# Performance work log

Hardware: AMD Instinct MI355X
Metric: run time of the kernel (lower is better)

## Reference

```python
import jax, jax.numpy as jnp
from jax import lax

D_MODEL = 2048
BATCH = 2
SEQ = 4096
DEPTH = 2
DEC_BATCH = 32
DEC_SEQ = 32
PAST_LEN = 2048

CHUNK = 64
N_MIXERS = 2
N_A_LAYERS = (DEPTH + 1) // 2
N_B_LAYERS = DEPTH // 2
HGRN_HEADS = 16
HGRN_DK = D_MODEL // HGRN_HEADS
HGRN_DV = D_MODEL // HGRN_HEADS
HGRN_QW = HGRN_HEADS * HGRN_DK
HGRN_VW = HGRN_HEADS * HGRN_DV
ATT_HEADS = 16
ATT_HEAD_DIM = D_MODEL // ATT_HEADS
N_PREV_CHUNKS = 8
BAND = N_PREV_CHUNKS * CHUNK
MAX_BACK = 2 * CHUNK
REL_ROWS = MAX_BACK + CHUNK
D_FF = 5632
CONV_W = 3
EPS = 1e-6


def rms_norm(x, g):
    xf = x.astype(jnp.float32)
    y = xf * lax.rsqrt(jnp.mean(xf * xf, axis=-1, keepdims=True) + EPS)
    return (y * g.astype(jnp.float32)).astype(x.dtype)


def gla_scan(q, k, v, log_f, S0):
    B, L, H, _ = q.shape
    blk = min(CHUNK, L)
    nb = L // blk

    def to_blocks(t):
        return t.astype(jnp.float32).reshape(B, nb, blk, H, t.shape[-1]).transpose(1, 0, 3, 2, 4)

    causal = jnp.tril(jnp.ones((blk, blk), dtype=bool))

    def step(S, inp):
        qc, kc, vc, gc = inp
        b = jnp.cumsum(gc, axis=2)
        diff = b[:, :, :, None, :] - b[:, :, None, :, :]
        decay = jnp.exp(jnp.where(causal[:, :, None], diff, -jnp.inf))
        scores = jnp.einsum('bhtsk,bhsk->bhts', qc[:, :, :, None, :] * decay, kc)
        o = (jnp.einsum('bhts,bhsv->bhtv', scores, vc)
             + jnp.einsum('bhtk,bhkv->bhtv', qc * jnp.exp(b), S))
        b_end = b[:, :, -1:, :]
        S = (jnp.exp(b_end[:, :, 0, :])[..., None] * S
             + jnp.einsum('bhsk,bhsv->bhkv', kc * jnp.exp(b_end - b), vc))
        return S, o

    S, o = lax.scan(step, S0.astype(jnp.float32), (to_blocks(q), to_blocks(k), to_blocks(v), to_blocks(log_f)))
    o = o.transpose(1, 0, 3, 2, 4).reshape(B, L, H, v.shape[-1])
    return o.astype(q.dtype), S.astype(S0.dtype)


def hgrn2_mixer(h, S0, w_in, lb, norm_o, w_o):
    B, L, _ = h.shape
    proj = h @ w_in
    q = proj[..., :HGRN_QW].reshape(B, L, HGRN_HEADS, HGRN_DK)
    fz = proj[..., HGRN_QW:2 * HGRN_QW].reshape(B, L, HGRN_HEADS, HGRN_DK).astype(jnp.float32)
    iv = proj[..., 2 * HGRN_QW:2 * HGRN_QW + HGRN_VW].reshape(B, L, HGRN_HEADS, HGRN_DV)
    g = proj[..., 2 * HGRN_QW + HGRN_VW:].reshape(B, L, HGRN_HEADS, HGRN_DV)
    lbh = lb.reshape(HGRN_HEADS, HGRN_DK)
    log_f = jnp.log(lbh + (1.0 - lbh) * jax.nn.sigmoid(fz))
    k = (1.0 - lbh) * jax.nn.sigmoid(-fz)
    o, S = gla_scan(q, k, iv, log_f, S0)
    o = rms_norm(o, norm_o) * jax.nn.silu(g)
    return o.reshape(B, L, HGRN_VW) @ w_o, S


def attn_project(h, w_qkv, q_norm, k_norm):
    B, L, _ = h.shape
    proj = h @ w_qkv
    q = proj[..., :D_MODEL].reshape(B, L, ATT_HEADS, ATT_HEAD_DIM)
    k = proj[..., D_MODEL:2 * D_MODEL].reshape(B, L, ATT_HEADS, ATT_HEAD_DIM)
    v = proj[..., 2 * D_MODEL:].reshape(B, L, ATT_HEADS, ATT_HEAD_DIM)
    return rms_norm(q, q_norm), rms_norm(k, k_norm), v


def band_attend(q, k, v, q_pos, k_pos, rel_bias):
    s = jnp.einsum('bnqhd,bnkhd->bnhqk', q, k).astype(jnp.float32) * (ATT_HEAD_DIM ** -0.5)
    rel = k_pos[:, None, :] - q_pos[:, :, None]
    idx = jnp.clip(rel, -MAX_BACK, CHUNK - 1) + MAX_BACK
    bias = jnp.transpose(rel_bias.astype(jnp.float32)[idx], (0, 3, 1, 2))
    q_chunk = (q_pos // CHUNK)[:, :, None]
    k_chunk = (k_pos // CHUNK)[:, None, :]
    valid = (k_pos[:, None, :] >= 0) & (k_chunk <= q_chunk) & (k_chunk >= q_chunk - N_PREV_CHUNKS)
    s = jnp.where(valid[None, :, None], s + bias[None], -jnp.inf)
    p = jax.nn.softmax(s, axis=-1).astype(v.dtype)
    return jnp.einsum('bnhqk,bnkhd->bnqhd', p, v)


def band_attn_prompt(h, w_qkv, q_norm, k_norm, rel_bias, w_o):
    B, L, _ = h.shape
    q, k, v = attn_project(h, w_qkv, q_norm, k_norm)
    nc = L // CHUNK
    pad = ((0, 0), (BAND, 0), (0, 0), (0, 0))
    idx = (jnp.arange(nc) * CHUNK)[:, None] + jnp.arange(BAND + CHUNK)[None, :]
    kb = jnp.pad(k, pad)[:, idx]
    vb = jnp.pad(v, pad)[:, idx]
    q_pos = jnp.arange(L).reshape(nc, CHUNK)
    o = band_attend(q.reshape(B, nc, CHUNK, ATT_HEADS, ATT_HEAD_DIM), kb, vb, q_pos, idx - BAND, rel_bias)
    keep = min(BAND, L)
    return o.reshape(B, L, D_MODEL) @ w_o, k[:, L - keep:], v[:, L - keep:]


def band_attn_sample(h, cache_k, cache_v, w_qkv, q_norm, k_norm, rel_bias, w_o):
    B, L, _ = h.shape
    q, k, v = attn_project(h, w_qkv, q_norm, k_norm)
    r = cache_k.shape[1]
    k_all = jnp.concatenate([cache_k.astype(k.dtype), k], axis=1)[:, None]
    v_all = jnp.concatenate([cache_v.astype(v.dtype), v], axis=1)[:, None]
    k_pos = jnp.arange(PAST_LEN - r, PAST_LEN + L)[None]
    q_pos = (PAST_LEN + jnp.arange(L))[None]
    o = band_attend(q[:, None], k_all, v_all, q_pos, k_pos, rel_bias)
    return o.reshape(B, L, D_MODEL) @ w_o, k, v


def conv_ffn(h, conv_state, w_in, conv_w, conv_b, w_down):
    L = h.shape[1]
    up = h @ w_in
    u = up[..., :D_FF]
    gate = up[..., D_FF:]
    u_ext = jnp.concatenate([conv_state.astype(u.dtype), u], axis=1)
    c = conv_b
    for j in range(CONV_W):
        c = c + u_ext[:, j:j + L] * conv_w[j]
    return (jax.nn.silu(c) * gate) @ w_down, u_ext[:, -(CONV_W - 1):]


def setup_inputs(seed: int = 0) -> dict:
    key = jax.random.key(seed)
    ks = jax.random.split(key, 24)

    def nrm(k, shape, scale):
        return jax.random.normal(k, shape, jnp.float32) * scale

    band_rows = min(BAND, PAST_LEN)
    return {
        "x_prompt": nrm(ks[0], (BATCH, SEQ, D_MODEL), 1.0),
        "x_sample": nrm(ks[1], (DEC_BATCH, DEC_SEQ, D_MODEL), 1.0),
        "state_a_S": nrm(ks[2], (N_A_LAYERS, DEC_BATCH, HGRN_HEADS, HGRN_DK, HGRN_DV), 0.5),
        "cache_b_k": nrm(ks[3], (N_B_LAYERS, DEC_BATCH, band_rows, ATT_HEADS, ATT_HEAD_DIM), 1.0),
        "cache_b_v": nrm(ks[4], (N_B_LAYERS, DEC_BATCH, band_rows, ATT_HEADS, ATT_HEAD_DIM), 1.0),
        "state_ffn_conv": nrm(ks[5], (DEPTH, DEC_BATCH, CONV_W - 1, D_FF), 1.0),
        "norm_mix": 1.0 + nrm(ks[6], (DEPTH, D_MODEL), 0.02),
        "norm_ffn": 1.0 + nrm(ks[7], (DEPTH, D_MODEL), 0.02),
        "a_w_in": nrm(ks[8], (N_A_LAYERS, D_MODEL, 2 * HGRN_QW + 2 * HGRN_VW), D_MODEL ** -0.5),
        "a_gamma_lb": nrm(ks[9], (DEPTH + 1, HGRN_QW), 1.0),
        "a_norm_o": 1.0 + nrm(ks[10], (N_A_LAYERS, HGRN_DV), 0.02),
        "a_w_o": nrm(ks[11], (N_A_LAYERS, HGRN_VW, D_MODEL), HGRN_VW ** -0.5),
        "b_w_qkv": nrm(ks[12], (N_B_LAYERS, D_MODEL, 3 * D_MODEL), D_MODEL ** -0.5),
        "b_q_norm": 1.0 + nrm(ks[13], (N_B_LAYERS, ATT_HEAD_DIM), 0.02),
        "b_k_norm": 1.0 + nrm(ks[14], (N_B_LAYERS, ATT_HEAD_DIM), 0.02),
        "b_rel_bias": nrm(ks[15], (N_B_LAYERS, REL_ROWS, ATT_HEADS), 0.1),
        "b_w_o": nrm(ks[16], (N_B_LAYERS, D_MODEL, D_MODEL), D_MODEL ** -0.5),
        "f_w_in": nrm(ks[17], (DEPTH, D_MODEL, 2 * D_FF), D_MODEL ** -0.5),
        "f_conv_w": nrm(ks[18], (DEPTH, CONV_W, D_FF), CONV_W ** -0.5),
        "f_conv_b": nrm(ks[19], (DEPTH, D_FF), 0.02),
        "f_w_down": nrm(ks[20], (DEPTH, D_FF, D_MODEL), D_FF ** -0.5),
    }


def reference(x_prompt, x_sample, state_a_S, cache_b_k, cache_b_v, state_ffn_conv,
              norm_mix, norm_ffn, a_w_in, a_gamma_lb, a_norm_o, a_w_o,
              b_w_qkv, b_q_norm, b_k_norm, b_rel_bias, b_w_o,
              f_w_in, f_conv_w, f_conv_b, f_w_down):
    lb_all = jnp.cumsum(jax.nn.softmax(a_gamma_lb.astype(jnp.float32), axis=0), axis=0)
    xp, xs = x_prompt, x_sample
    B = x_prompt.shape[0]
    a_Sp, a_Ss, b_kp, b_vp, b_ks, b_vs, f_cp, f_cs = [], [], [], [], [], [], [], []
    for i in range(DEPTH):
        j = i // N_MIXERS
        hp = rms_norm(xp, norm_mix[i])
        hs = rms_norm(xs, norm_mix[i])
        if i % N_MIXERS == 0:
            S_zero = jnp.zeros((B, HGRN_HEADS, HGRN_DK, HGRN_DV), jnp.float32)
            yp, Sp = hgrn2_mixer(hp, S_zero, a_w_in[j], lb_all[i], a_norm_o[j], a_w_o[j])
            ys, Ss = hgrn2_mixer(hs, state_a_S[j], a_w_in[j], lb_all[i], a_norm_o[j], a_w_o[j])
            a_Sp.append(Sp)
            a_Ss.append(Ss)
        else:
            yp, kp, vp = band_attn_prompt(hp, b_w_qkv[j], b_q_norm[j], b_k_norm[j], b_rel_bias[j], b_w_o[j])
            ys, ks_, vs_ = band_attn_sample(hs, cache_b_k[j], cache_b_v[j], b_w_qkv[j], b_q_norm[j],
                                            b_k_norm[j], b_rel_bias[j], b_w_o[j])
            b_kp.append(kp)
            b_vp.append(vp)
            b_ks.append(ks_)
            b_vs.append(vs_)
        xp = xp + yp
        xs = xs + ys
        conv_zero = jnp.zeros((B, CONV_W - 1, D_FF), xp.dtype)
        fp, cp = conv_ffn(rms_norm(xp, norm_ffn[i]), conv_zero, f_w_in[i], f_conv_w[i], f_conv_b[i], f_w_down[i])
        fs, cs = conv_ffn(rms_norm(xs, norm_ffn[i]), state_ffn_conv[i], f_w_in[i], f_conv_w[i], f_conv_b[i], f_w_down[i])
        xp = xp + fp
        xs = xs + fs
        f_cp.append(cp)
        f_cs.append(cs)
    return (xp, xs, jnp.stack(a_Sp), jnp.stack(a_Ss), jnp.stack(b_kp), jnp.stack(b_vp),
            jnp.stack(b_ks), jnp.stack(b_vs), jnp.stack(f_cp), jnp.stack(f_cs))
```

## Files before the change

kernel.hip:

```cpp
#include <hip/hip_runtime.h>
#include <hip/hip_cooperative_groups.h>
#include <cstdio>
#include <cstdint>
namespace cg = cooperative_groups;

#define DI __device__ __forceinline__
#define LAS __attribute__((address_space(3)))
#define GAS __attribute__((address_space(1)))
typedef unsigned short bf16;
typedef short bf16x8 __attribute__((ext_vector_type(8)));
typedef float f32x2 __attribute__((ext_vector_type(2)));
typedef float f32x4 __attribute__((ext_vector_type(4)));
typedef float f32x16 __attribute__((ext_vector_type(16)));
typedef unsigned u32x2 __attribute__((ext_vector_type(2)));
typedef unsigned u32x4 __attribute__((ext_vector_type(4)));
typedef __bf16 bf16x2_t __attribute__((ext_vector_type(2)));

#ifndef EN_MASK
#define EN_MASK 0xffffu
#endif
#ifndef REP_MASK
#define REP_MASK 0
#endif
#ifndef MK_N_LAUNCHES
// ... 41 lines not shown
DI float fsigmoid(float z) { return 1.f / (1.f + __expf(-z)); }
DI float fsilu(float z) { return z / (1.f + __expf(-z)); }
DI int crow(int reg, int h) { return (reg & 3) + 8 * (reg >> 2) + 4 * h; }
#define MFMA32(a, b, c) __builtin_amdgcn_mfma_f32_32x32x16_bf16((a), (b), (c), 0, 0, 0)

namespace pg8 {
constexpr int BM = 256, BK = 64, HALF = 128, HTB = HALF * BK * 2, STAGE_BYTES = 8 * HTB, NXCD = 8, WGM = 8;
DI int lds_byte(int r, int c) { const int st = (r >> 4) * 2 + (c >> 5), rr = r & 15, cc = c & 31, ob = rr * 64 + cc * 2; return st * 1024 + (ob ^ (((ob >> 9) & 1) << 5)); }
DI void stage_rc(int b, int& R, int& C) { const int st = b / 1024, sb = b % 1024, swz = sb ^ (((sb >> 9) & 1) << 5); R = (st >> 1) * 16 + swz / 64; C = (st & 1) * 32 + (swz % 64) / 2; }
DI int perm32(int rho) { const int n = rho >> 4, i = rho & 15; return 8 * (i >> 2) + 4 * n + (i & 3); }
struct Unit { int pm, pn, kb0, nkt, slice; };
struct Gemm { const bf16* A; const bf16* Bt; int M, N, K; };
struct StaticOrder {
    int nM, nN, nwg, G, c, tail, nblk, nitems;
    DI void init(int M, int N, int K, int G_, int c_, int tail_) { tail = tail_; nM = tail ? TP / BM : M / BM; nN = N / BM; nwg = nM * nN; G = G_; c = c_; nblk = K / 128; nitems = nwg + (tail ? 256 : 0); }
    DI bool next(int i, Unit& u) const {
        const long L = (long)i * G + c; if (L >= nitems) return false;
        u.slice = -1; u.kb0 = 0; u.nkt = nblk * 2;
        if (L >= nwg) { const int j = (int)L - nwg, uu = j & 31; u.slice = j >> 5; u.pm = TP / BM + (uu >> 3); u.pn = uu & 7;
            const int base = nblk / 8, rem = nblk % 8; u.kb0 = u.slice * base + (u.slice < rem ? u.slice : rem); u.nkt = 2 * (base + (u.slice < rem ? 1 : 0)); return true; }
        int wgid = (int)L; { const int q = nwg / NXCD, r = nwg % NXCD, xcd = wgid % NXCD, off = wgid / NXCD; wgid = (xcd < r ? xcd * (q + 1) : r * (q + 1) + (xcd - r) * q) + off; }
        const int nig = WGM * nN, gid = wgid / nig, fm = gid * WGM, gsz = (nM - fm) < WGM ? (nM - fm) : WGM;
        u.pm = fm + ((wgid % nig) % gsz); u.pn = (wgid % nig) / gsz; return true;
    }
};

struct Epi {
    int mode;
    int ldo;
    bf16* ob;
    float* of; const float* resP; const float* resS;
    const float* lb; float* logf; unsigned char* wsb;
    float* part;
    DI bool perm() const { return mode != 2; }
    DI void operator()(const f32x4 (&acc)[2][2][4][2], const Unit& u, int wr, int wc, int fr, int fq) const {
        const int row0 = u.pm * BM + wr * 64 + fr;
        if (mode == 2 && u.slice >= 0) {
            const int col0 = u.pn * BM + wc * 32 + 4 * fq;
#pragma unroll
            for (int ai = 0; ai < 2; ++ai)
#pragma unroll
                for (int m = 0; m < 4; ++m) {
                    float* op = part + ((size_t)u.slice * TS + (row0 + ai * HALF + m * 16 - TP)) * D + col0;
#pragma unroll
                    for (int bj = 0; bj < 2; ++bj)
#pragma unroll
                        for (int n = 0; n < 2; ++n) *(f32x4*)(op + bj * HALF + n * 16) = acc[ai][bj][m][n];
                }
        } else if (mode == 2) {
            const int col0 = u.pn * BM + wc * 32 + 4 * fq;
#pragma unroll
            for (int ai = 0; ai < 2; ++ai) {
                f32x4 rr[4][2][2];
#pragma unroll
                for (int m = 0; m < 4; ++m) {
                    const int row = row0 + ai * HALF + m * 16;
                    const float* rp = (row < TP ? resP + (size_t)row * D : resS + (size_t)(row - TP) * D) + col0;
#pragma unroll
                    for (int bj = 0; bj < 2; ++bj)
#pragma unroll
                        for (int n = 0; n < 2; ++n) rr[m][bj][n] = *(const f32x4*)(rp + bj * HALF + n * 16);
                }
#pragma unroll
                for (int m = 0; m < 4; ++m) {
                    float* op = of + (size_t)(row0 + ai * HALF + m * 16) * D + col0;
#pragma unroll
                    for (int bj = 0; bj < 2; ++bj)
#pragma unroll
                        for (int n = 0; n < 2; ++n) *(f32x4*)(op + bj * HALF + n * 16) = rr[m][bj][n] + acc[ai][bj][m][n];
                }
            }
        } else if (mode == 1) {
            const int col0 = u.pn * BM + wc * 32 + 8 * fq;
#pragma unroll
            for (int ai = 0; ai < 2; ++ai)
#pragma unroll
                for (int m = 0; m < 4; ++m) {
                    bf16* op = ob + (size_t)(row0 + ai * HALF + m * 16) * ldo + col0;
#pragma unroll
                    for (int bj = 0; bj < 2; ++bj) { const f32x4 v0 = acc[ai][bj][m][0], v1 = acc[ai][bj][m][1];
                        u32x4 o; o.x = pk2(v0.x, v0.y); o.y = pk2(v0.z, v0.w); o.z = pk2(v1.x, v1.y); o.w = pk2(v1.z, v1.w);
                        *(u32x4*)(op + bj * HALF) = o; }
                }
        } else {
            const int type = u.pn >> 3, col0 = (u.pn & 7) * BM + wc * 32 + 8 * fq;
#pragma unroll
            for (int bj = 0; bj < 2; ++bj) {
                const int col = col0 + bj * HALF;
                f32x4 l0 = {0.f, 0.f, 0.f, 0.f}, l1 = l0;
                if (type == 1) { l0 = *(const f32x4*)(lb + col); l1 = *(const f32x4*)(lb + col + 4); }
#pragma unroll
                for (int ai = 0; ai < 2; ++ai)
#pragma unroll
                    for (int m = 0; m < 4; ++m) {
                        const size_t off = (size_t)(row0 + ai * HALF + m * 16) * D + col;
                        f32x4 v0 = acc[ai][bj][m][0], v1 = acc[ai][bj][m][1];
                        if (type == 1) {
#pragma unroll
                            for (int e = 0; e < 4; ++e) { v0[e] = __logf(l0[e] + (1.f - l0[e]) * fsigmoid(v0[e])); v1[e] = __logf(l1[e] + (1.f - l1[e]) * fsigmoid(v1[e])); }
                            *(f32x4*)(logf + off) = v0; *(f32x4*)(logf + off + 4) = v1;
                        } else {
                            if (type == 3) {
#pragma unroll
                                for (int e = 0; e < 4; ++e) { v0[e] = fsilu(v0[e]); v1[e] = fsilu(v1[e]); }
// ... 83 lines not shown
        for (int a = 0; a < 2; ++a)
#pragma unroll
            for (int b = 0; b < 2; ++b)
#pragma unroll
                for (int m = 0; m < 4; ++m)
#pragma unroll
                    for (int n = 0; n < 2; ++n) acc[a][b][m][n] = (f32x4){0.f, 0.f, 0.f, 0.f};
        cur = nxt; cA = nA; cB = nB; ++ui;
    }
    PG8_WAIT_V(0);
    if (wr == 0) PG8_BAR;
    PG8_BAR;
#undef PG8_SA
#undef PG8_SB
#undef PG8_STAGE
#undef PG8_LDA
#undef PG8_LDB
#undef PG8_MMA
#undef PG8_WAIT_V
#undef PG8_WAIT_L
#undef PG8_BAR
#undef PG8_SCHED
}
}

struct Frame {
    Params p; LAS unsigned char* lds; int tid, lane, wave, G, bid;
    bf16 *WinA, *WoA, *Wqkv, *WoB, *Fin0, *Fin1, *Fdn0, *Fdn1;
    float* LB; bf16 *HB, *QB;
    float* LOGF; bf16 *VB, *SG; float *OI, *LOCAL, *DEC;
    bf16 *QKV, *KN, *KS, *VT, *VTS, *UP, *ACT;
};

DI void transpose_item(const float* __restrict__ W, int K, int N, bf16* __restrict__ WT, LAS float* scr, int item, int lane) {
    const int nblk = N / 64, kb = item / nblk, nb = item % nblk, k0 = 64 * kb, n0 = 64 * nb;
    const int lr = lane >> 4, lc = (lane & 15) * 4;
    f32x4 v[16];
    const float* src = W + (size_t)(k0 + lr) * N + n0 + lc;
#pragma unroll
    for (int i = 0; i < 16; ++i) v[i] = *(const f32x4*)(src + (size_t)(4 * i) * N);
#pragma unroll
    for (int i = 0; i < 16; ++i) { LAS float* d = scr + (4 * i + lr) * 65 + lc; d[0] = v[i].x; d[1] = v[i].y; d[2] = v[i].z; d[3] = v[i].w; }
    asm volatile("s_waitcnt lgkmcnt(0)" ::: "memory");
    const int c = lane & 7;
#pragma unroll
    for (int j = 0; j < 8; ++j) { const int n = (lane >> 3) + 8 * j; const LAS float* s = scr + (8 * c) * 65 + n;
        u32x4 o; o.x = pk2(s[0 * 65], s[1 * 65]); o.y = pk2(s[2 * 65], s[3 * 65]); o.z = pk2(s[4 * 65], s[5 * 65]); o.w = pk2(s[6 * 65], s[7 * 65]);
        *(u32x4*)(WT + (size_t)(n0 + n) * K + k0 + 8 * c) = o; }
    asm volatile("s_waitcnt lgkmcnt(0)" ::: "memory");
}
DI void rms_row(const float* __restrict__ xrow, const float* __restrict__ g, bf16* __restrict__ orow, int lane, const float* __restrict__ part, float* __restrict__ xdst) {
    const f32x4* xr = (const f32x4*)xrow + lane; const f32x4* gr = (const f32x4*)g + lane;
    f32x4 v[8]; float s = 0.f;
#pragma unroll
    for (int j = 0; j < 8; ++j) v[j] = xr[64 * j];
    if (part) {
#pragma unroll
        for (int sl = 0; sl < 8; ++sl) { const f32x4* pr = (const f32x4*)(part + (size_t)sl * TS * D) + lane;
#pragma unroll
            for (int j = 0; j < 8; ++j) v[j] += pr[64 * j]; }
#pragma unroll
        for (int j = 0; j < 8; ++j) ((f32x4*)xdst + lane)[64 * j] = v[j];
    }
#pragma unroll
    for (int j = 0; j < 8; ++j) s += (v[j].x * v[j].x + v[j].y * v[j].y) + (v[j].z * v[j].z + v[j].w * v[j].w);
    const float rstd = rsqrtf(wave_sum(s) * (1.f / D) + EPS);
    u32x2* o8 = (u32x2*)orow + lane;
#pragma unroll
    for (int j = 0; j < 8; ++j) { const f32x4 gg = gr[64 * j]; u32x2 o; o.x = pk2(v[j].x * rstd * gg.x, v[j].y * rstd * gg.y); o.y = pk2(v[j].z * rstd * gg.z, v[j].w * rstd * gg.w); o8[64 * j] = o; }
}
DI void rms_phase(Frame& F, const float* srcP, const float* srcS, const float* g, const float* part, float* xs) {
    const int gw = F.bid * NWAVES + F.wave, NGW = F.G * NWAVES;
    for (int m = gw; m < T; m += NGW) {
        if (m < TP) rms_row(srcP + (size_t)m * D, g, F.HB + (size_t)m * D, F.lane, nullptr, nullptr);
        else rms_row(srcS + (size_t)(m - TP) * D, g, F.HB + (size_t)m * D, F.lane, part ? part + (size_t)(m - TP) * D : nullptr, xs + (size_t)(m - TP) * D);
    }
}
DI void fin_phase(Frame& F, float* xs, const float* part) {
    const int gt = F.bid * NTHR + F.tid, NGT = F.G * NTHR;
    for (int it = gt; it < TS * D / 4; it += NGT) {
        f32x4 v = ((const f32x4*)xs)[it];
#pragma unroll
        for (int sl = 0; sl < 8; ++sl) v += ((const f32x4*)(part + (size_t)sl * TS * D))[it];
        ((f32x4*)xs)[it] = v;
    }
}
DI void p0_phase(Frame& F) {
    const Params& p = F.p;
    LAS float* scr = (LAS float*)(F.lds + F.wave * 16640);
    const int gw = F.bid * NWAVES + F.wave, NGW = F.G * NWAVES;
    constexpr int I_WINA = (D / 64) * (NWIN / 64), I_WO = (D / 64) * (D / 64), I_QKV = (D / 64) * (NQKV / 64), I_FIN = (D / 64) * (NUP / 64), I_FDN = (FF / 64) * (D / 64);
    constexpr int NITEMS = I_WINA + 2 * I_WO + I_QKV + 2 * I_FIN + 2 * I_FDN;
    for (int it = gw; it < NITEMS; it += NGW) {
        int r = it;
        if (r < I_WINA) { transpose_item(p.a_w_in, D, NWIN, F.WinA, scr, r, F.lane); continue; } r -= I_WINA;
        if (r < I_WO) { transpose_item(p.a_w_o, D, D, F.WoA, scr, r, F.lane); continue; } r -= I_WO;
        if (r < I_QKV) { transpose_item(p.b_w_qkv, D, NQKV, F.Wqkv, scr, r, F.lane); continue; } r -= I_QKV;
        if (r < I_WO) { transpose_item(p.b_w_o, D, D, F.WoB, scr, r, F.lane); continue; } r -= I_WO;
        if (r < I_FIN) { transpose_item(p.f_w_in, D, NUP, F.Fin0, scr, r, F.lane); continue; } r -= I_FIN;
        if (r < I_FIN) { transpose_item(p.f_w_in + (size_t)D * NUP, D, NUP, F.Fin1, scr, r, F.lane); continue; } r -= I_FIN;
        if (r < I_FDN) { transpose_item(p.f_w_down, FF, D, F.Fdn0, scr, r, F.lane); continue; } r -= I_FDN;
        transpose_item(p.f_w_down + (size_t)FF * D, FF, D, F.Fdn1, scr, r, F.lane);
    }
    for (int c = F.bid * NTHR + F.tid; c < D; c += F.G * NTHR) {
        const float g0 = p.a_gamma[c], g1 = p.a_gamma[D + c], g2 = p.a_gamma[2 * D + c];
        const float mx = fmaxf(g0, fmaxf(g1, g2));
        const float e0 = __expf(g0 - mx), e1 = __expf(g1 - mx), e2 = __expf(g2 - mx);
        F.LB[c] = e0 / (e0 + e1 + e2);
    }
    rms_phase(F, p.x_prompt, p.x_sample, p.norm_mix, nullptr, nullptr);
}

constexpr int GLA_UNITS = 2048 + 512;
constexpr int QT_STRIDE = 136, TT_STRIDE = 72;
constexpr int L_BCUM = 0, L_QT = 32768, L_KT = L_QT + 64 * QT_STRIDE * 2, L_KHT = L_KT + 64 * QT_STRIDE * 2, L_VT = L_KHT + 128 * TT_STRIDE * 2, L_PM = L_VT + 128 * TT_STRIDE * 2, L_GLA_END = L_PM + 64 * TT_STRIDE * 2;
static_assert(L_GLA_END <= LDS_BYTES, "gla lds");

DI f32x16 mma_lds(const LAS bf16* A, int astride, int arow0, const LAS bf16* B, int bstride, int brow0, int nks, int lane) {
    f32x16 acc; for (int i = 0; i < 16; ++i) acc[i] = 0.f;
    const int r = lane & 31, hf = lane >> 5;
    const LAS bf16* ap = A + (arow0 + r) * astride + 8 * hf; const LAS bf16* bp = B + (brow0 + r) * bstride + 8 * hf;
    for (int ks = 0; ks < nks; ++ks) { const bf16x8 a = *(const LAS bf16x8*)(ap + 16 * ks), b = *(const LAS bf16x8*)(bp + 16 * ks); acc = MFMA32(a, b, acc); }
    return acc;
}

template <int BLK>
DI void gla_a_unit(Frame& F, int u, int row0, int h) {
    LAS float* bcum = (LAS float*)(F.lds + L_BCUM);
    LAS bf16* qt = (LAS bf16*)(F.lds + L_QT); LAS bf16* kt = (LAS bf16*)(F.lds + L_KT); LAS bf16* khT = (LAS bf16*)(F.lds + L_KHT);
    LAS bf16* vT = (LAS bf16*)(F.lds + L_VT); LAS bf16* Pm = (LAS bf16*)(F.lds + L_PM);
    const int tid = F.tid, lane = F.lane, w = F.wave;
    const size_t hoff = (size_t)h * HD;
    constexpr int SEG = BLK / 4;
// ... 129 lines not shown
    __syncthreads();
    {
        constexpr int TPR = NTHR / BLK;
        constexpr int CPT = 128 / TPR;
        const int t = tid / TPR, j = tid % TPR, c0 = j * CPT;
        float v[CPT]; float ss = 0.f;
#pragma unroll
        for (int e = 0; e < CPT; ++e) { v[e] = ob[t * OB_STRIDE + c0 + e]; ss += v[e] * v[e]; }
#pragma unroll
        for (int o = 1; o < TPR; o <<= 1) ss += __shfl_xor(ss, o);
        const float rstd = rsqrtf(ss * (1.f / HD) + EPS);
        const size_t goff = (size_t)(row0 + t) * D + hoff + c0;
#pragma unroll
        for (int e8 = 0; e8 < CPT / 8; ++e8) {
            const u32x4 sg = *(const u32x4*)(F.SG + goff + 8 * e8);
            const f32x4 n0 = *(const f32x4*)(F.p.a_norm_o + c0 + 8 * e8), n1 = *(const f32x4*)(F.p.a_norm_o + c0 + 8 * e8 + 4);
            const float* vv = v + 8 * e8;
            u32x4 o;
            o.x = pk2(vv[0] * rstd * n0.x * bflo(sg.x), vv[1] * rstd * n0.y * bfhi(sg.x));
            o.y = pk2(vv[2] * rstd * n0.z * bflo(sg.y), vv[3] * rstd * n0.w * bfhi(sg.y));
            o.z = pk2(vv[4] * rstd * n1.x * bflo(sg.z), vv[5] * rstd * n1.y * bfhi(sg.z));
            o.w = pk2(vv[6] * rstd * n1.z * bflo(sg.w), vv[7] * rstd * n1.w * bfhi(sg.w));
            *(u32x4*)(F.HB + goff + 8 * e8) = o;
        }
    }
    __syncthreads();
}
DI void gla_c_phase(Frame& F) {
    for (int u = F.bid; u < GLA_UNITS; u += F.G) {
        if (u < 2048) { const int b = u >> 10, h = (u >> 6) & 15, c = u & 63; gla_c_unit<64>(F, F.LOCAL + (size_t)u * 16384, b * SEQ + c * 64, h); }
        else { const int su = u - 2048, b = su >> 4, h = su & 15; gla_c_unit<32>(F, F.p.state_a_S + (size_t)su * 16384, TP + b * 32, h); }
    }
}
DI void conv_phase(Frame& F, int layer) {
    const Params& p = F.p;
    const int gt = F.bid * NTHR + F.tid, NGT = F.G * NTHR;
    constexpr int NCG = FF / 8, NSEG = T / 32;
    const float* cw = p.f_conv_w + (size_t)layer * 3 * FF; const float* cb = p.f_conv_b + (size_t)layer * FF;
    for (int it = gt; it < NSEG * NCG; it += NGT) {
        const int seg = it / NCG, c0 = (it % NCG) * 8;
        const bool smp = seg >= 256; const int r0 = seg * 32;
        const bool first = smp || ((seg & 127) == 0), lastseg = smp || ((seg & 127) == 127);
        float w0[8], w1[8], w2[8], bb[8], um2[8], um1[8];
#pragma unroll
        for (int e = 0; e < 8; ++e) { w0[e] = cw[c0 + e]; w1[e] = cw[FF + c0 + e]; w2[e] = cw[2 * FF + c0 + e]; bb[e] = cb[c0 + e]; um2[e] = 0.f; um1[e] = 0.f; }
        if (first) {
            if (smp) { const float* st = p.conv_state + ((size_t)(layer * 32 + (seg - 256)) * 2) * FF + c0;
#pragma unroll
                for (int e = 0; e < 8; ++e) { um2[e] = st[e]; um1[e] = st[FF + e]; } }
        } else {
            const u32x4 a = *(const u32x4*)(F.UP + (size_t)(r0 - 2) * NUP + c0), b = *(const u32x4*)(F.UP + (size_t)(r0 - 1) * NUP + c0);
            um2[0] = bflo(a.x); um2[1] = bfhi(a.x); um2[2] = bflo(a.y); um2[3] = bfhi(a.y); um2[4] = bflo(a.z); um2[5] = bfhi(a.z); um2[6] = bflo(a.w); um2[7] = bfhi(a.w);
            um1[0] = bflo(b.x); um1[1] = bfhi(b.x); um1[2] = bflo(b.y); um1[3] = bfhi(b.y); um1[4] = bflo(b.z); um1[5] = bfhi(b.z); um1[6] = bflo(b.w); um1[7] = bfhi(b.w);
        }
        for (int t0 = 0; t0 < 32; t0 += 4) {
            u32x4 uu[4], gg[4];
#pragma unroll
            for (int j = 0; j < 4; ++j) { const size_t ro = (size_t)(r0 + t0 + j) * NUP + c0; uu[j] = *(const u32x4*)(F.UP + ro); gg[j] = *(const u32x4*)(F.UP + ro + FF); }
#pragma unroll
            for (int j = 0; j < 4; ++j) {
                const float uc[8] = {bflo(uu[j].x), bfhi(uu[j].x), bflo(uu[j].y), bfhi(uu[j].y), bflo(uu[j].z), bfhi(uu[j].z), bflo(uu[j].w), bfhi(uu[j].w)};
                const float gc[8] = {bflo(gg[j].x), bfhi(gg[j].x), bflo(gg[j].y), bfhi(gg[j].y), bflo(gg[j].z), bfhi(gg[j].z), bflo(gg[j].w), bfhi(gg[j].w)};
                float a[8];
#pragma unroll
                for (int e = 0; e < 8; ++e) { const float c = bb[e] + um2[e] * w0[e] + um1[e] * w1[e] + uc[e] * w2[e]; a[e] = fsilu(c) * gc[e]; um2[e] = um1[e]; um1[e] = uc[e]; }
                u32x4 o; o.x = pk2(a[0], a[1]); o.y = pk2(a[2], a[3]); o.z = pk2(a[4], a[5]); o.w = pk2(a[6], a[7]);
                *(u32x4*)(F.ACT + (size_t)(r0 + t0 + j) * FF + c0) = o;
            }
        }
        if (lastseg) {
            float* dst = smp ? p.out + O_CS + ((size_t)(layer * 32 + (seg - 256)) * 2) * FF + c0 : p.out + O_CP + ((size_t)(layer * 2 + (seg >> 7)) * 2) * FF + c0;
#pragma unroll
            for (int e = 0; e < 8; ++e) { dst[e] = um2[e]; dst[FF + e] = um1[e]; }
        }
    }
}
DI void prep_phase(Frame& F) {
    const Params& p = F.p;
    const int gw = F.bid * NWAVES + F.wave, NGW = F.G * NWAVES, lane = F.lane;
    const float qscale = 0.08838834764831845f * 1.4426950408889634f;
    for (int m = gw; m < T; m += NGW) {
        const bf16* src = F.QKV + (size_t)m * NQKV + lane * 8;
        const bool smp = m >= TP; const int b = smp ? (m - TP) >> 5 : m >> 12, t = smp ? (m - TP) & 31 : m & 4095;
        const int hc = (lane & 15) * 8;
        u32x4 xq[4], xk[4], xv[4];
#pragma unroll
        for (int j = 0; j < 4; ++j) { xq[j] = *(const u32x4*)(src + j * 512); xk[j] = *(const u32x4*)(src + D + j * 512); xv[j] = *(const u32x4*)(src + 2 * D + j * 512); }
        float* ko = nullptr; float* vo = nullptr;
        if (smp) { ko = p.out + O_KSM + (size_t)(m - TP) * D + lane * 8; vo = p.out + O_VSM + (size_t)(m - TP) * D + lane * 8; }
        else if (t >= SEQ - 512) { ko = p.out + O_KP + ((size_t)b * 512 + (t - (SEQ - 512))) * D + lane * 8; vo = p.out + O_VP + ((size_t)b * 512 + (t - (SEQ - 512))) * D + lane * 8; }
        const f32x4 gq0 = *(const f32x4*)(p.b_q_norm + hc), gq1 = *(const f32x4*)(p.b_q_norm + hc + 4);
        const f32x4 gk0 = *(const f32x4*)(p.b_k_norm + hc), gk1 = *(const f32x4*)(p.b_k_norm + hc + 4);
        bf16* qdst = F.QB + (size_t)m * D + lane * 8;
        bf16* kdst = smp ? F.KS + ((size_t)b * SROWS + 512 + t) * D + lane * 8 : F.KN + (size_t)m * D + lane * 8;
#pragma unroll
        for (int j = 0; j < 4; ++j) {
            { const u32x4 x = xq[j]; const float v[8] = {bflo(x.x), bfhi(x.x), bflo(x.y), bfhi(x.y), bflo(x.z), bfhi(x.z), bflo(x.w), bfhi(x.w)};
              float ss = 0.f;
#pragma unroll
              for (int e = 0; e < 8; ++e) ss += v[e] * v[e];
              ss += __shfl_xor(ss, 1); ss += __shfl_xor(ss, 2); ss += __shfl_xor(ss, 4); ss += __shfl_xor(ss, 8);
              const float rstd = rsqrtf(ss * (1.f / HD) + EPS) * qscale;
              u32x4 o; o.x = pk2(v[0] * rstd * gq0.x, v[1] * rstd * gq0.y); o.y = pk2(v[2] * rstd * gq0.z, v[3] * rstd * gq0.w);
              o.z = pk2(v[4] * rstd * gq1.x, v[5] * rstd * gq1.y); o.w = pk2(v[6] * rstd * gq1.z, v[7] * rstd * gq1.w);
              *(u32x4*)(qdst + j * 512) = o; }
            { const u32x4 x = xk[j]; const float v[8] = {bflo(x.x), bfhi(x.x), bflo(x.y), bfhi(x.y), bflo(x.z), bfhi(x.z), bflo(x.w), bfhi(x.w)};
// ... 284 lines not shown

__global__ void __launch_bounds__(NTHR, 2) fwd_megakernel(Params prm) {
    extern __shared__ __attribute__((aligned(16))) unsigned char lds_raw[];
    cg::grid_group grid = cg::this_grid();
    float* const X0 = prm.out;
    volatile LAS unsigned* bst = (volatile LAS unsigned*)((LAS unsigned char*)lds_raw + (LDS_BYTES - 16));
    if (threadIdx.x < 4) bst[threadIdx.x] = 0u;
    __syncthreads();
    XcdBarrier xbar = xcd_barrier_post((unsigned*)(prm.ws + WS_BAR), bst);
    for (int ph = prm.ph_lo; ph < prm.ph_hi; ++ph) {
      for (int rep = 0, nrep = 1 + ((REP_MASK >> ph) & 1); rep < nrep; ++rep) {
        int tid_ = threadIdx.x; asm volatile("" : "+v"(tid_));
        size_t zoff = 0; asm volatile("" : "+s"(zoff));
        unsigned char* ws = prm.ws + zoff;
        float* X = X0 + zoff;
        Frame F;
        F.p = prm; F.lds = (LAS unsigned char*)lds_raw;
        F.tid = tid_; F.lane = F.tid & 63; F.wave = __builtin_amdgcn_readfirstlane(F.tid >> 6); F.G = gridDim.x; F.bid = blockIdx.x;
        F.WinA = (bf16*)(ws + WS_WINA); F.WoA = (bf16*)(ws + WS_WOA); F.Wqkv = (bf16*)(ws + WS_WQKV); F.WoB = (bf16*)(ws + WS_WOB);
        F.Fin0 = (bf16*)(ws + WS_FIN0); F.Fin1 = (bf16*)(ws + WS_FIN1); F.Fdn0 = (bf16*)(ws + WS_FDN0); F.Fdn1 = (bf16*)(ws + WS_FDN1);
        F.LB = (float*)(ws + WS_LB); F.HB = (bf16*)(ws + WS_HB); F.QB = (bf16*)(ws + WS_QB);
        F.LOGF = (float*)(ws + WS_LOGF); F.VB = (bf16*)(ws + WS_VB); F.SG = (bf16*)(ws + WS_SG); F.OI = (float*)(ws + WS_OI); F.LOCAL = (float*)(ws + WS_LOCAL); F.DEC = (float*)(ws + WS_DEC);
        F.QKV = (bf16*)(ws + WS_QKV); F.KN = (bf16*)(ws + WS_KN); F.KS = (bf16*)(ws + WS_KS); F.VT = (bf16*)(ws + WS_VT); F.VTS = (bf16*)(ws + WS_VTS);
        F.UP = (bf16*)(ws + WS_UP); F.ACT = (bf16*)(ws + WS_ACT);
        switch (ph) {
        case PH_P0: if (EN_MASK & 1) p0_phase(F); break;
        case PH_GLA_A: if (EN_MASK & 2) gla_a_phase(F); break;
        case PH_SCAN: if (EN_MASK & 4) scan_phase(F); break;
        case PH_GLA_C: if (EN_MASK & 8) gla_c_phase(F); break;
        case PH_RMS_F0: if (EN_MASK & 16) rms_phase(F, X, prm.x_sample, prm.norm_ffn, (const float*)(ws + WS_PART), X + (size_t)TP * D); break;
        case PH_RMS_M1: if (EN_MASK & 16) rms_phase(F, X, X + (size_t)TP * D, prm.norm_mix + D, (const float*)(ws + WS_PART), X + (size_t)TP * D); break;
        case PH_RMS_F1: if (EN_MASK & 16) rms_phase(F, X, X + (size_t)TP * D, prm.norm_ffn + D, (const float*)(ws + WS_PART), X + (size_t)TP * D); break;
        case PH_FIN: fin_phase(F, X + (size_t)TP * D, (const float*)(ws + WS_PART)); break;
        case PH_CONV0: if (EN_MASK & 32) conv_phase(F, 0); break;
        case PH_CONV1: if (EN_MASK & 32) conv_phase(F, 1); break;
        case PH_PREP: if (EN_MASK & 64) prep_phase(F); break;
        case PH_ATTN: if (EN_MASK & 128) attn_phase(F); break;
        default: if (EN_MASK & 256) {
            pg8::Gemm g; pg8::Epi E; E.mode = 2; E.ldo = D; E.ob = nullptr; E.of = X; E.resP = X; E.resS = X + (size_t)TP * D;
            E.lb = F.LB; E.logf = F.LOGF; E.wsb = ws;
            g.A = F.HB; g.M = T; g.K = D; g.N = D; g.Bt = F.WoA;
            if (ph == PH_G1) { g.Bt = F.WinA; g.N = NWIN; E.mode = 0; }
            else if (ph == PH_G2) { g.Bt = F.WoA; E.resP = prm.x_prompt; E.resS = prm.x_sample; }
            else if (ph == PH_G3_0 || ph == PH_G3_1) { g.Bt = (ph == PH_G3_1) ? F.Fin1 : F.Fin0; g.N = NUP; E.mode = 1; E.ob = F.UP; E.ldo = NUP; }
            else if (ph == PH_G4_0 || ph == PH_G4_1) { g.A = F.ACT; g.Bt = (ph == PH_G4_1) ? F.Fdn1 : F.Fdn0; g.K = FF; }
            else if (ph == PH_G5) { g.Bt = F.Wqkv; g.N = NQKV; E.mode = 1; E.ob = F.QKV; E.ldo = NQKV; }
            else { g.Bt = F.WoB; }
            E.part = (float*)(ws + WS_PART);
            pg8::StaticOrder S; S.init(g.M, g.N, g.K, F.G, F.bid, E.mode == 2);
            pg8::gemm_phase(F.lds, g, S, E, F.tid);
        } break;
        }
      }
        if (prm.ph_hi > 1000) grid.sync();
        if (ph + 1 < prm.ph_hi) xcd_barrier(xbar);
    }
}

extern "C" void kernel_launch(void* const* d_in, const int* in_sizes, int n_in, void* d_out, int out_size, void* d_ws, size_t ws_size, hipStream_t stream) {
    static int grid_blocks = 0;
    if (!grid_blocks) {
        int dev = 0, cus = 0, per_cu = 0;
        hipGetDevice(&dev);
        hipDeviceGetAttribute(&cus, hipDeviceAttributeMultiprocessorCount, dev);
        if (hipFuncSetAttribute((const void*)fwd_megakernel, hipFuncAttributeMaxDynamicSharedMemorySize, LDS_BYTES) != hipSuccess) fprintf(stderr, "kernel_launch: hipFuncSetAttribute failed\n");
        hipOccupancyMaxActiveBlocksPerMultiprocessor(&per_cu, (const void*)fwd_megakernel, NTHR, LDS_BYTES);
        if (per_cu < 1) per_cu = 1;
        if (per_cu > 1) per_cu = 1;
        grid_blocks = cus * per_cu;
        if (n_in != 21 || (size_t)out_size != O_END || ws_size < WS_END) fprintf(stderr, "kernel_launch: unexpected sizes n_in %d out %d ws %zu (need %zu)\n", n_in, out_size, ws_size, (size_t)WS_END);
    }
    Params p{};
    p.x_prompt = (const float*)d_in[0]; p.x_sample = (const float*)d_in[1]; p.state_a_S = (const float*)d_in[2]; p.cache_k = (const float*)d_in[3]; p.cache_v = (const float*)d_in[4];
    p.conv_state = (const float*)d_in[5]; p.norm_mix = (const float*)d_in[6]; p.norm_ffn = (const float*)d_in[7]; p.a_w_in = (const float*)d_in[8]; p.a_gamma = (const float*)d_in[9];
    p.a_norm_o = (const float*)d_in[10]; p.a_w_o = (const float*)d_in[11]; p.b_w_qkv = (const float*)d_in[12]; p.b_q_norm = (const float*)d_in[13]; p.b_k_norm = (const float*)d_in[14];
    p.b_rel_bias = (const float*)d_in[15]; p.b_w_o = (const float*)d_in[16]; p.f_w_in = (const float*)d_in[17]; p.f_conv_w = (const float*)d_in[18]; p.f_conv_b = (const float*)d_in[19];
    p.f_w_down = (const float*)d_in[20];
    p.out = (float*)d_out; p.ws = (unsigned char*)d_ws;
#if MK_N_LAUNCHES == 1
    p.ph_lo = 0; p.ph_hi = NPH;
    if (hipMemsetAsync((char*)d_ws + WS_BAR, 0, 16384, stream) != hipSuccess) fprintf(stderr, "kernel_launch: memset of barrier words failed\n");
// ... 11 lines not shown
```

Measured before the change: 2.871 ms.

## Fuse causal depthwise conv and gating into ConvFFN up-projection GEMM epilogue

Interleaves the up-projection weight columns so each GEMM tile holds matching u and gate columns. The epilogue then applies the width-3 causal depthwise conv (neighbour rows fetched with DPP lane shifts), SiLU and gating, and writes the ACT buffer directly instead of materialising UP. Rows at 32-row block edges cannot see their predecessors in registers, so raw u/g values are spilled to a workspace edge buffer. A much smaller fix-up phase then recomputes those two rows per block and writes the conv state. This removes a full read/write pass over the large UP tensor, at the cost of a heavier epilogue and reliance on the MFMA output lane layout and the WS_PART scratch region.

```diff
diff --git a/kernel.hip b/kernel.hip
--- a/kernel.hip
+++ b/kernel.hip
@@ -97,6 +97,7 @@
     float* of; const float* resP; const float* resS;
     const float* lb; float* logf; unsigned char* wsb;
     float* part;
+    const float* cw; const float* cbias; bf16* act; float* edge;
     DI bool perm() const { return mode != 2; }
     DI void operator()(const f32x4 (&acc)[2][2][4][2], const Unit& u, int wr, int wc, int fr, int fq) const {
         const int row0 = u.pm * BM + wr * 64 + fr;
@@ -135,6 +136,39 @@
                         for (int n = 0; n < 2; ++n) *(f32x4*)(op + bj * HALF + n * 16) = rr[m][bj][n] + acc[ai][bj][m][n];
                 }
             }
+        } else if (mode == 3) {
+            const int cc0 = u.pn * HALF + wc * 32 + 8 * fq;
+            float w0[8], w1[8], w2[8], cb[8];
+            { const f32x4 a0 = *(const f32x4*)(cw + cc0), a1 = *(const f32x4*)(cw + cc0 + 4), b0 = *(const f32x4*)(cw + FF + cc0), b1 = *(const f32x4*)(cw + FF + cc0 + 4);
+              const f32x4 c0 = *(const f32x4*)(cw + 2 * FF + cc0), c1 = *(const f32x4*)(cw + 2 * FF + cc0 + 4), d0 = *(const f32x4*)(cbias + cc0), d1 = *(const f32x4*)(cbias + cc0 + 4);
+#pragma unroll
+              for (int e = 0; e < 4; ++e) { w0[e] = a0[e]; w0[4 + e] = a1[e]; w1[e] = b0[e]; w1[4 + e] = b1[e]; w2[e] = c0[e]; w2[4 + e] = c1[e]; cb[e] = d0[e]; cb[4 + e] = d1[e]; } }
+            float* const eu_first = edge; float* const eg_first = edge + (size_t)(T / 32) * 2 * FF; float* const eu_last = edge + (size_t)(T / 32) * 4 * FF;
+#pragma unroll
+            for (int ai = 0; ai < 2; ++ai)
+#pragma unroll
+                for (int m = 0; m < 4; ++m) {
+                    const int row = row0 + ai * HALF + m * 16, hb = row >> 5;
+                    float a[8];
+#pragma unroll
+                    for (int n = 0; n < 2; ++n)
+#pragma unroll
+                        for (int e = 0; e < 4; ++e) {
+                            const float cur = acc[ai][0][m][n][e];
+                            const float prv = (m & 1) ? acc[ai][0][m - 1][n][e] : 0.f;
+                            const int ci = __float_as_int(cur), pi = __float_as_int(prv);
+                            const int r1 = __builtin_amdgcn_update_dpp(0, pi, 0x121, 0xf, 0xf, false), r2 = __builtin_amdgcn_update_dpp(0, pi, 0x122, 0xf, 0xf, false);
+                            const float p1 = __int_as_float(__builtin_amdgcn_update_dpp(r1, ci, 0x111, 0xf, 0xf, false));
+                            const float p2 = __int_as_float(__builtin_amdgcn_update_dpp(r2, ci, 0x112, 0xf, 0xf, false));
+                            const int k = 4 * n + e;
+                            a[k] = fsilu(cb[k] + p2 * w0[k] + p1 * w1[k] + cur * w2[k]) * acc[ai][1][m][n][e];
+                        }
+                    const bool first2 = ((m & 1) == 0) && (fr < 2), last2 = ((m & 1) == 1) && (fr >= 14);
+                    if (!first2) { u32x4 o; o.x = pk2(a[0], a[1]); o.y = pk2(a[2], a[3]); o.z = pk2(a[4], a[5]); o.w = pk2(a[6], a[7]); *(u32x4*)(act + (size_t)row * FF + cc0) = o; }
+                    else { float* du = eu_first + ((size_t)hb * 2 + fr) * FF + cc0; float* dg = eg_first + ((size_t)hb * 2 + fr) * FF + cc0;
+                        *(f32x4*)du = acc[ai][0][m][0]; *(f32x4*)(du + 4) = acc[ai][0][m][1]; *(f32x4*)dg = acc[ai][1][m][0]; *(f32x4*)(dg + 4) = acc[ai][1][m][1]; }
+                    if (last2) { float* du = eu_last + ((size_t)hb * 2 + (fr - 14)) * FF + cc0; *(f32x4*)du = acc[ai][0][m][0]; *(f32x4*)(du + 4) = acc[ai][0][m][1]; }
+                }
         } else if (mode == 1) {
             const int col0 = u.pn * BM + wc * 32 + 8 * fq;
 #pragma unroll
@@ -284,7 +318,7 @@
     bf16 *QKV, *KN, *KS, *VT, *VTS, *UP, *ACT;
 };
 
-DI void transpose_item(const float* __restrict__ W, int K, int N, bf16* __restrict__ WT, LAS float* scr, int item, int lane) {
+DI void transpose_item(const float* __restrict__ W, int K, int N, bf16* __restrict__ WT, LAS float* scr, int item, int lane, const bool ilv = false) {
     const int nblk = N / 64, kb = item / nblk, nb = item % nblk, k0 = 64 * kb, n0 = 64 * nb;
     const int lr = lane >> 4, lc = (lane & 15) * 4;
     f32x4 v[16];
@@ -298,7 +332,8 @@
 #pragma unroll
     for (int j = 0; j < 8; ++j) { const int n = (lane >> 3) + 8 * j; const LAS float* s = scr + (8 * c) * 65 + n;
         u32x4 o; o.x = pk2(s[0 * 65], s[1 * 65]); o.y = pk2(s[2 * 65], s[3 * 65]); o.z = pk2(s[4 * 65], s[5 * 65]); o.w = pk2(s[6 * 65], s[7 * 65]);
-        *(u32x4*)(WT + (size_t)(n0 + n) * K + k0 + 8 * c) = o; }
+        int nd = n0 + n; if (ilv) nd = (nd < FF) ? (((nd >> 7) << 8) + (nd & 127)) : ((((nd - FF) >> 7) << 8) + 128 + ((nd - FF) & 127));
+        *(u32x4*)(WT + (size_t)nd * K + k0 + 8 * c) = o; }
     asm volatile("s_waitcnt lgkmcnt(0)" ::: "memory");
 }
 DI void rms_row(const float* __restrict__ xrow, const float* __restrict__ g, bf16* __restrict__ orow, int lane, const float* __restrict__ part, float* __restrict__ xdst) {
@@ -349,8 +384,8 @@
         if (r < I_WO) { transpose_item(p.a_w_o, D, D, F.WoA, scr, r, F.lane); continue; } r -= I_WO;
         if (r < I_QKV) { transpose_item(p.b_w_qkv, D, NQKV, F.Wqkv, scr, r, F.lane); continue; } r -= I_QKV;
         if (r < I_WO) { transpose_item(p.b_w_o, D, D, F.WoB, scr, r, F.lane); continue; } r -= I_WO;
-        if (r < I_FIN) { transpose_item(p.f_w_in, D, NUP, F.Fin0, scr, r, F.lane); continue; } r -= I_FIN;
-        if (r < I_FIN) { transpose_item(p.f_w_in + (size_t)D * NUP, D, NUP, F.Fin1, scr, r, F.lane); continue; } r -= I_FIN;
+        if (r < I_FIN) { transpose_item(p.f_w_in, D, NUP, F.Fin0, scr, r, F.lane, true); continue; } r -= I_FIN;
+        if (r < I_FIN) { transpose_item(p.f_w_in + (size_t)D * NUP, D, NUP, F.Fin1, scr, r, F.lane, true); continue; } r -= I_FIN;
         if (r < I_FDN) { transpose_item(p.f_w_down, FF, D, F.Fdn0, scr, r, F.lane); continue; } r -= I_FDN;
         transpose_item(p.f_w_down + (size_t)FF * D, FF, D, F.Fdn1, scr, r, F.lane);
     }
@@ -546,46 +581,39 @@
         else { const int su = u - 2048, b = su >> 4, h = su & 15; gla_c_unit<32>(F, F.p.state_a_S + (size_t)su * 16384, TP + b * 32, h); }
     }
 }
-DI void conv_phase(Frame& F, int layer) {
+DI void convfix_phase(Frame& F, int layer, const float* edge) {
     const Params& p = F.p;
     const int gt = F.bid * NTHR + F.tid, NGT = F.G * NTHR;
-    constexpr int NCG = FF / 8, NSEG = T / 32;
-    const float* cw = p.f_conv_w + (size_t)layer * 3 * FF; const float* cb = p.f_conv_b + (size_t)layer * FF;
-    for (int it = gt; it < NSEG * NCG; it += NGT) {
-        const int seg = it / NCG, c0 = (it % NCG) * 8;
-        const bool smp = seg >= 256; const int r0 = seg * 32;
-        const bool first = smp || ((seg & 127) == 0), lastseg = smp || ((seg & 127) == 127);
-        float w0[8], w1[8], w2[8], bb[8], um2[8], um1[8];
-#pragma unroll
-        for (int e = 0; e < 8; ++e) { w0[e] = cw[c0 + e]; w1[e] = cw[FF + c0 + e]; w2[e] = cw[2 * FF + c0 + e]; bb[e] = cb[c0 + e]; um2[e] = 0.f; um1[e] = 0.f; }
+    constexpr int NCG = FF / 8, NHB = T / 32;
+    const float* cw = p.f_conv_w + (size_t)layer * 3 * FF; const float* cbp = p.f_conv_b + (size_t)layer * FF;
+    const float* eu_first = edge; const float* eg_first = edge + (size_t)NHB * 2 * FF; const float* eu_last = edge + (size_t)NHB * 4 * FF;
+    for (int it = gt; it < NHB * NCG; it += NGT) {
+        const int hb = it / NCG, c0 = (it % NCG) * 8;
+        const bool smp = hb >= 256; const bool first = smp || ((hb & 127) == 0), lastb = smp || ((hb & 127) == 127);
+        float um2[8], um1[8], u0[8], u1[8], g0[8], g1[8], w0[8], w1[8], w2[8], bb[8];
+#pragma unroll
+        for (int e = 0; e < 8; ++e) { w0[e] = cw[c0 + e]; w1[e] = cw[FF + c0 + e]; w2[e] = cw[2 * FF + c0 + e]; bb[e] = cbp[c0 + e]; um2[e] = 0.f; um1[e] = 0.f;
+            u0[e] = eu_first[((size_t)hb * 2) * FF + c0 + e]; u1[e] = eu_first[((size_t)hb * 2 + 1) * FF + c0 + e];
+            g0[e] = eg_first[((size_t)hb * 2) * FF + c0 + e]; g1[e] = eg_first[((size_t)hb * 2 + 1) * FF + c0 + e]; }
         if (first) {
-            if (smp) { const float* st = p.conv_state + ((size_t)(layer * 32 + (seg - 256)) * 2) * FF + c0;
+            if (smp) { const float* st = p.conv_state + ((size_t)(layer * 32 + (hb - 256)) * 2) * FF + c0;
 #pragma unroll
                 for (int e = 0; e < 8; ++e) { um2[e] = st[e]; um1[e] = st[FF + e]; } }
         } else {
-            const u32x4 a = *(const u32x4*)(F.UP + (size_t)(r0 - 2) * NUP + c0), b = *(const u32x4*)(F.UP + (size_t)(r0 - 1) * NUP + c0);
-            um2[0] = bflo(a.x); um2[1] = bfhi(a.x); um2[2] = bflo(a.y); um2[3] = bfhi(a.y); um2[4] = bflo(a.z); um2[5] = bfhi(a.z); um2[6] = bflo(a.w); um2[7] = bfhi(a.w);
-            um1[0] = bflo(b.x); um1[1] = bfhi(b.x); um1[2] = bflo(b.y); um1[3] = bfhi(b.y); um1[4] = bflo(b.z); um1[5] = bfhi(b.z); um1[6] = bflo(b.w); um1[7] = bfhi(b.w);
-        }
-        for (int t0 = 0; t0 < 32; t0 += 4) {
-            u32x4 uu[4], gg[4];
-#pragma unroll
-            for (int j = 0; j < 4; ++j) { const size_t ro = (size_t)(r0 + t0 + j) * NUP + c0; uu[j] = *(const u32x4*)(F.UP + ro); gg[j] = *(const u32x4*)(F.UP + ro + FF); }
-#pragma unroll
-            for (int j = 0; j < 4; ++j) {
-                const float uc[8] = {bflo(uu[j].x), bfhi(uu[j].x), bflo(uu[j].y), bfhi(uu[j].y), bflo(uu[j].z), bfhi(uu[j].z), bflo(uu[j].w), bfhi(uu[j].w)};
-                const float gc[8] = {bflo(gg[j].x), bfhi(gg[j].x), bflo(gg[j].y), bfhi(gg[j].y), bflo(gg[j].z), bfhi(gg[j].z), bflo(gg[j].w), bfhi(gg[j].w)};
-                float a[8];
-#pragma unroll
-                for (int e = 0; e < 8; ++e) { const float c = bb[e] + um2[e] * w0[e] + um1[e] * w1[e] + uc[e] * w2[e]; a[e] = fsilu(c) * gc[e]; um2[e] = um1[e]; um1[e] = uc[e]; }
-                u32x4 o; o.x = pk2(a[0], a[1]); o.y = pk2(a[2], a[3]); o.z = pk2(a[4], a[5]); o.w = pk2(a[6], a[7]);
-                *(u32x4*)(F.ACT + (size_t)(r0 + t0 + j) * FF + c0) = o;
-            }
-        }
-        if (lastseg) {
-            float* dst = smp ? p.out + O_CS + ((size_t)(layer * 32 + (seg - 256)) * 2) * FF + c0 : p.out + O_CP + ((size_t)(layer * 2 + (seg >> 7)) * 2) * FF + c0;
-#pragma unroll
-            for (int e = 0; e < 8; ++e) { dst[e] = um2[e]; dst[FF + e] = um1[e]; }
+#pragma unroll
+            for (int e = 0; e < 8; ++e) { um2[e] = eu_last[((size_t)(hb - 1) * 2) * FF + c0 + e]; um1[e] = eu_last[((size_t)(hb - 1) * 2 + 1) * FF + c0 + e]; }
+        }
+        float a0[8], a1[8];
+#pragma unroll
+        for (int e = 0; e < 8; ++e) { a0[e] = fsilu(bb[e] + um2[e] * w0[e] + um1[e] * w1[e] + u0[e] * w2[e]) * g0[e]; a1[e] = fsilu(bb[e] + um1[e] * w0[e] + u0[e] * w1[e] + u1[e] * w2[e]) * g1[e]; }
+        u32x4 o; o.x = pk2(a0[0], a0[1]); o.y = pk2(a0[2], a0[3]); o.z = pk2(a0[4], a0[5]); o.w = pk2(a0[6], a0[7]);
+        *(u32x4*)(F.ACT + (size_t)(hb * 32) * FF + c0) = o;
+        o.x = pk2(a1[0], a1[1]); o.y = pk2(a1[2], a1[3]); o.z = pk2(a1[4], a1[5]); o.w = pk2(a1[6], a1[7]);
+        *(u32x4*)(F.ACT + (size_t)(hb * 32 + 1) * FF + c0) = o;
+        if (lastb) {
+            float* dst = smp ? p.out + O_CS + ((size_t)(layer * 32 + (hb - 256)) * 2) * FF + c0 : p.out + O_CP + ((size_t)(layer * 2 + (hb >> 7)) * 2) * FF + c0;
+#pragma unroll
+            for (int e = 0; e < 8; ++e) { dst[e] = eu_last[((size_t)hb * 2) * FF + c0 + e]; dst[FF + e] = eu_last[((size_t)hb * 2 + 1) * FF + c0 + e]; }
         }
     }
 }
@@ -936,21 +964,21 @@
         case PH_RMS_M1: if (EN_MASK & 16) rms_phase(F, X, X + (size_t)TP * D, prm.norm_mix + D, (const float*)(ws + WS_PART), X + (size_t)TP * D); break;
         case PH_RMS_F1: if (EN_MASK & 16) rms_phase(F, X, X + (size_t)TP * D, prm.norm_ffn + D, (const float*)(ws + WS_PART), X + (size_t)TP * D); break;
         case PH_FIN: fin_phase(F, X + (size_t)TP * D, (const float*)(ws + WS_PART)); break;
-        case PH_CONV0: if (EN_MASK & 32) conv_phase(F, 0); break;
-        case PH_CONV1: if (EN_MASK & 32) conv_phase(F, 1); break;
+        case PH_CONV0: if (EN_MASK & 32) convfix_phase(F, 0, (const float*)(ws + WS_PART)); break;
+        case PH_CONV1: if (EN_MASK & 32) convfix_phase(F, 1, (const float*)(ws + WS_PART)); break;
         case PH_PREP: if (EN_MASK & 64) prep_phase(F); break;
         case PH_ATTN: if (EN_MASK & 128) attn_phase(F); break;
         default: if (EN_MASK & 256) {
-            pg8::Gemm g; pg8::Epi E; E.mode = 2; E.ldo = D; E.ob = nullptr; E.of = X; E.resP = X; E.resS = X + (size_t)TP * D;
+            pg8::Gemm g; pg8::Epi E; E.mode = 2; E.cw = nullptr; E.cbias = nullptr; E.ldo = D; E.ob = nullptr; E.of = X; E.resP = X; E.resS = X + (size_t)TP * D;
             E.lb = F.LB; E.logf = F.LOGF; E.wsb = ws;
             g.A = F.HB; g.M = T; g.K = D; g.N = D; g.Bt = F.WoA;
             if (ph == PH_G1) { g.Bt = F.WinA; g.N = NWIN; E.mode = 0; }
             else if (ph == PH_G2) { g.Bt = F.WoA; E.resP = prm.x_prompt; E.resS = prm.x_sample; }
-            else if (ph == PH_G3_0 || ph == PH_G3_1) { g.Bt = (ph == PH_G3_1) ? F.Fin1 : F.Fin0; g.N = NUP; E.mode = 1; E.ob = F.UP; E.ldo = NUP; }
+            else if (ph == PH_G3_0 || ph == PH_G3_1) { const int l = (ph == PH_G3_1); g.Bt = l ? F.Fin1 : F.Fin0; g.N = NUP; E.mode = 3; E.cw = prm.f_conv_w + (size_t)l * 3 * FF; E.cbias = prm.f_conv_b + (size_t)l * FF; }
             else if (ph == PH_G4_0 || ph == PH_G4_1) { g.A = F.ACT; g.Bt = (ph == PH_G4_1) ? F.Fdn1 : F.Fdn0; g.K = FF; }
             else if (ph == PH_G5) { g.Bt = F.Wqkv; g.N = NQKV; E.mode = 1; E.ob = F.QKV; E.ldo = NQKV; }
             else { g.Bt = F.WoB; }
-            E.part = (float*)(ws + WS_PART);
+            E.part = (float*)(ws + WS_PART); E.act = F.ACT; E.edge = (float*)(ws + WS_PART);
             pg8::StaticOrder S; S.init(g.M, g.N, g.K, F.G, F.bid, E.mode == 2);
             pg8::gemm_phase(F.lds, g, S, E, F.tid);
         } break;
```

Result: no change. 2.815 ms (-2.0%).
